# Kernel optimization log

Measured on AMD Instinct MI355X. Metric: run time of the kernel, lower is better.

Reference implementation:

```python
"""Hybrid streaming-encoder trunk: DEPTH layers of a single sandwich-normalised mixer sub-layer.

Each layer: h = RMSNorm(x); one combined input projection h @ w_in whose columns are split
among three parallel token-mixer branches (each also gets a SiLU gate path of its own width):
  A  multi-scale causal pooling mixer (PoolFormer style, windows 2/4/8/16, cumulative-sum form)
  B  differential attention (Diff-Transformer) with block-causal chunk mask and a shared
     T5 relative-position bias
  C  chunked spatial-gating MLP (gMLP) with lower-triangular 128x128 position mixing per group
Each branch is projected to D_MODEL, the three are merged by per-channel sigmoid gates computed
from h, then one output projection, RMSNorm (post), residual add.

Inputs:  x (BATCH, SEQ, D_MODEL) float32 plus per-layer parameters stacked over DEPTH and one
         relative-bias table shared by all layers.
Output:  (BATCH, SEQ, D_MODEL)
"""
import math
import jax, jax.numpy as jnp
from jax import lax

D_MODEL = 2048
BATCH = 2
SEQ = 4096
DEPTH = 4

CHUNK = 64
N_BRANCH = 3
BRANCH_W = 3 * D_MODEL // 8
D_IN = 9 * BRANCH_W
POOL_WINDOWS = (2, 4, 8, 16)
POOL_GROUPS = len(POOL_WINDOWS)
POOL_GW = BRANCH_W // POOL_GROUPS
DA_QK_DIM = 64
DA_V_DIM = 2 * DA_QK_DIM
DA_HEADS = BRANCH_W // DA_V_DIM
Q_BLOCK = 128
NUM_BUCKETS = 32
MAX_DISTANCE = 128
SGU_CHUNK = 128
SGU_GW = 128
SGU_GROUPS = BRANCH_W // SGU_GW
EPS = 1e-6
NEG_INF = -1e30


def rmsnorm(x, g):
    xf = x.astype(jnp.float32)
    y = xf * lax.rsqrt(jnp.mean(xf * xf, axis=-1, keepdims=True) + EPS)
    return (y * g.astype(jnp.float32)).astype(x.dtype)


def layernorm(x, g, b):
    xf = x.astype(jnp.float32)
    mu = jnp.mean(xf, axis=-1, keepdims=True)
    var = jnp.mean(jnp.square(xf - mu), axis=-1, keepdims=True)
    y = (xf - mu) * lax.rsqrt(var + EPS)
    return (y * g.astype(jnp.float32) + b.astype(jnp.float32)).astype(x.dtype)


def pool_mixer(xa, w, scale):
    """xa (B,S,BRANCH_W); per group g: trailing mean over POOL_WINDOWS[g] frames minus the frame."""
    B, S, _ = xa.shape
    xg = xa.reshape(B, S, POOL_GROUPS, POOL_GW).astype(jnp.float32)
    c = jnp.cumsum(xg, axis=1)
    c = jnp.concatenate([jnp.zeros_like(c[:, :1]), c], axis=1)
    t = jnp.arange(S)
    outs = []
    for g, wl in enumerate(POOL_WINDOWS):
        cg = c[:, :, g]
        upper = cg[:, 1:]
        lower = jnp.concatenate([jnp.zeros_like(cg[:, :wl - 1]), cg[:, :S + 1 - wl]], axis=1)
        count = jnp.minimum(t + 1, wl).astype(jnp.float32)[None, :, None]
        outs.append((upper - lower) / count - xg[:, :, g])
    pooled = jnp.stack(outs, axis=2).astype(xa.dtype)
    mixed = jnp.einsum('bsgc,gcd->bsgd', pooled, w)
    return mixed.reshape(B, S, BRANCH_W) * scale


def t5_bucket(rel):
    """Bidirectional T5 bucketing of rel = key_pos - query_pos."""
    half = NUM_BUCKETS // 2
    max_exact = half // 2
    n = jnp.abs(rel)
    nf = jnp.maximum(n, max_exact).astype(jnp.float32)
    large = max_exact + (jnp.log(nf / max_exact) / math.log(MAX_DISTANCE / max_exact)
                         * (half - max_exact)).astype(jnp.int32)
    large = jnp.minimum(large, half - 1)
    return jnp.where(rel > 0, half, 0) + jnp.where(n < max_exact, n, large)


def diff_attention(q, k, v, lam, subln_g, rel_bias, lambda_init):
    """q,k,v (B,S,BRANCH_W); returns (B,S,BRANCH_W)."""
    B, S, _ = q.shape
    q = q.reshape(B, S, DA_HEADS, 2, DA_QK_DIM)
    k = k.reshape(B, S, DA_HEADS, 2, DA_QK_DIM)
    v = v.reshape(B, S, DA_HEADS, DA_V_DIM)
    lamf = lam.astype(jnp.float32)
    lam_full = (jnp.exp(jnp.sum(lamf[0] * lamf[1])) - jnp.exp(jnp.sum(lamf[2] * lamf[3]))
                + lambda_init)
    n_blocks = S // Q_BLOCK
    qb = q.reshape(B, n_blocks, Q_BLOCK, DA_HEADS, 2, DA_QK_DIM).transpose(1, 0, 2, 3, 4, 5)
    k1, k2 = k[..., 0, :], k[..., 1, :]
    k_pos = jnp.arange(S)
    k_chunk = k_pos // CHUNK
    table = rel_bias.astype(jnp.float32)
    scale = DA_QK_DIM ** -0.5

    def block(args):
        qblk, bi = args
        q_pos = bi * Q_BLOCK + jnp.arange(Q_BLOCK)
        mask = k_chunk[None, :] <= (q_pos // CHUNK)[:, None]
        bias = table[t5_bucket(k_pos[None, :] - q_pos[:, None])]
        bias = bias.transpose(2, 0, 1)[None]
        s1 = jnp.einsum('bqhd,bkhd->bhqk', qblk[..., 0, :], k1).astype(jnp.float32) * scale + bias
        s2 = jnp.einsum('bqhd,bkhd->bhqk', qblk[..., 1, :], k2).astype(jnp.float32) * scale + bias
        p1 = jax.nn.softmax(jnp.where(mask, s1, NEG_INF), axis=-1)
        p2 = jax.nn.softmax(jnp.where(mask, s2, NEG_INF), axis=-1)
        attn = (p1 - lam_full * p2).astype(v.dtype)
        return jnp.einsum('bhqk,bkhd->bqhd', attn, v)

    o = lax.map(block, (qb, jnp.arange(n_blocks)))
    o = o.transpose(1, 0, 2, 3, 4).reshape(B, S, DA_HEADS, DA_V_DIM)
    o = rmsnorm(o, subln_g) * (1.0 - lambda_init)
    return o.reshape(B, S, BRANCH_W)


def spatial_gating(u, v, norm_g, norm_b, w_s, b_s):
    """u,v (B,S,BRANCH_W); v mixed over positions within 128-frame chunks, per channel group."""
    B, S, _ = u.shape
    v = layernorm(v, norm_g, norm_b)
    nc = S // SGU_CHUNK
    vc = v.reshape(B, nc, SGU_CHUNK, SGU_GROUPS, SGU_GW)
    w_m = w_s * jnp.tril(jnp.ones((SGU_CHUNK, SGU_CHUNK), w_s.dtype))
    mixed = jnp.einsum('gpq,bnqgc->bnpgc', w_m, vc) + b_s.T[None, None, :, :, None]
    return u * mixed.reshape(B, S, BRANCH_W)


def hybrid_layer(x, rel_bias, g_pre, w_in, w_gate, pool_w, pool_scale, lam, subln_g,
                 sgu_norm_g, sgu_norm_b, sgu_w, sgu_b, w_branch, w_out, g_post, lambda_init):
    B, S, D = x.shape
    h = rmsnorm(x, g_pre)
    proj = h @ w_in
    a_x, a_g, q, k, v, b_g, c_u, c_v, c_g = jnp.split(proj, 9, axis=-1)
    y_a = pool_mixer(a_x, pool_w, pool_scale) * jax.nn.silu(a_g)
    y_b = diff_attention(q, k, v, lam, subln_g, rel_bias, lambda_init) * jax.nn.silu(b_g)
    y_c = spatial_gating(jax.nn.gelu(c_u), jax.nn.gelu(c_v), sgu_norm_g, sgu_norm_b,
                         sgu_w, sgu_b) * jax.nn.silu(c_g)
    branches = jnp.stack([y_a, y_b, y_c], axis=2)
    up = jnp.einsum('bsnw,nwd->bsnd', branches, w_branch)
    gates = jax.nn.sigmoid(h @ w_gate).reshape(B, S, N_BRANCH, D)
    merged = jnp.sum(gates * up, axis=2)
    out = merged @ w_out
    return x + rmsnorm(out, g_post)


def setup_inputs(seed: int = 0) -> dict:
    key = jax.random.key(seed)
    ks = jax.random.split(key, 16)
    f32 = jnp.float32
    nrm = lambda k, shape, s: jax.random.normal(k, shape, f32) * s
    return {
        "x": nrm(ks[0], (BATCH, SEQ, D_MODEL), 1.0),
        "rel_bias": nrm(ks[1], (NUM_BUCKETS, DA_HEADS), 0.5),
        "g_pre": 1.0 + nrm(ks[2], (DEPTH, D_MODEL), 0.05),
        "w_in": nrm(ks[3], (DEPTH, D_MODEL, D_IN), D_MODEL ** -0.5),
        "w_gate": nrm(ks[4], (DEPTH, D_MODEL, N_BRANCH * D_MODEL), D_MODEL ** -0.5),
        "pool_w": nrm(ks[5], (DEPTH, POOL_GROUPS, POOL_GW, POOL_GW), POOL_GW ** -0.5),
        "pool_scale": 1.0 + nrm(ks[6], (DEPTH, BRANCH_W), 0.05),
        "lam": nrm(ks[7], (DEPTH, 4, DA_QK_DIM), 0.1),
        "subln_g": 1.0 + nrm(ks[8], (DEPTH, DA_V_DIM), 0.05),
        "sgu_norm_g": 1.0 + nrm(ks[9], (DEPTH, BRANCH_W), 0.05),
        "sgu_norm_b": nrm(ks[10], (DEPTH, BRANCH_W), 0.02),
        "sgu_w": nrm(ks[11], (DEPTH, SGU_GROUPS, SGU_CHUNK, SGU_CHUNK), SGU_CHUNK ** -0.5),
        "sgu_b": 1.0 + nrm(ks[12], (DEPTH, SGU_GROUPS, SGU_CHUNK), 0.02),
        "w_branch": nrm(ks[13], (DEPTH, N_BRANCH, BRANCH_W, D_MODEL), BRANCH_W ** -0.5),
        "w_out": nrm(ks[14], (DEPTH, D_MODEL, D_MODEL), D_MODEL ** -0.5),
        "g_post": 1.0 + nrm(ks[15], (DEPTH, D_MODEL), 0.05),
    }


def reference(x, rel_bias, g_pre, w_in, w_gate, pool_w, pool_scale, lam, subln_g,
              sgu_norm_g, sgu_norm_b, sgu_w, sgu_b, w_branch, w_out, g_post):
    for i in range(DEPTH):
        lambda_init = 0.8 - 0.6 * math.exp(-0.3 * i)
        x = hybrid_layer(x, rel_bias, g_pre[i], w_in[i], w_gate[i], pool_w[i], pool_scale[i],
                         lam[i], subln_g[i], sgu_norm_g[i], sgu_norm_b[i], sgu_w[i], sgu_b[i],
                         w_branch[i], w_out[i], g_post[i], lambda_init)
    return x
```

## Files before the change

### kernel.hip

```cpp
#include <hip/hip_runtime.h>
#include <hip/hip_cooperative_groups.h>
#include <cstdio>
#include <cstdint>
namespace cg = cooperative_groups;
#ifndef REP_MASK
#define REP_MASK 0
#endif
namespace pg8 {
#define PG8_LAS __attribute__((address_space(3)))
typedef unsigned short bf16_t;
typedef short bf16x8 __attribute__((ext_vector_type(8)));
typedef float f32x4 __attribute__((ext_vector_type(4)));
typedef unsigned u32x4 __attribute__((ext_vector_type(4)));
constexpr int BM = 256, BK = 64, HALF = 128, HTB = HALF * BK * 2  , STAGE_BYTES = 8 * HTB, NXCD = 8, WGM = 8;

__host__ __device__ __forceinline__ int lds_byte(int r, int c) { const int st = (r >> 4) * 2 + (c >> 5), rr = r & 15, cc = c & 31, ob = rr * 64 + cc * 2; return st * 1024 + (ob ^ (((ob >> 9) & 1) << 5)); }
__host__ __device__ __forceinline__ void stage_rc(int b, int& R, int& C) { const int st = b / 1024, sb = b % 1024, swz = sb ^ (((sb >> 9) & 1) << 5); R = (st >> 1) * 16 + swz / 64; C = (st & 1) * 32 + (swz % 64) / 2; }
__host__ __device__ __forceinline__ int perm32(int rho) { const int n = rho >> 4, i = rho & 15; return 8 * (i >> 2) + 4 * n + (i & 3); }

struct Unit { int pm, pn; };
struct Gemm { const bf16_t* A; const bf16_t* Bt; int M, N, K; };

struct StaticOrder {
    int nM, nN, nwg, G, c;
// ... 303 lines not shown
__device__ __forceinline__ float wave_sum(float v) {
#pragma unroll
    for (int o = 1; o < 64; o <<= 1) v += __shfl_xor(v, o);
    return v;
}
__device__ __forceinline__ float dot4(f32x4 a) { return (a.x * a.x + a.y * a.y) + (a.z * a.z + a.w * a.w); }

__device__ __forceinline__ void transpose_item(const float* W, int K, int N, bf16_t* WT, int row_off, LAS float* scr, int item, int lane) {
    const int nblk = N / 32, kb = item / nblk, nb = item % nblk, k0 = 64 * kb, n0 = 32 * nb;
#pragma unroll 8
    for (int i = 0; i < 32; ++i) { const int kk = 2 * i + (lane >> 5); scr[kk * 33 + (lane & 31)] = W[(size_t)(k0 + kk) * N + n0 + (lane & 31)]; }
    asm volatile("s_waitcnt lgkmcnt(0)" ::: "memory");
    const int c = lane & 7;
#pragma unroll
    for (int j = 0; j < 4; ++j) { const int n = (lane >> 3) + 8 * j; const LAS float* s = scr + (8 * c) * 33 + n;
        u32x4 o; o.x = cvt_pk_bf16(s[0 * 33], s[1 * 33]); o.y = cvt_pk_bf16(s[2 * 33], s[3 * 33]); o.z = cvt_pk_bf16(s[4 * 33], s[5 * 33]); o.w = cvt_pk_bf16(s[6 * 33], s[7 * 33]);
        *(u32x4*)(WT + (size_t)(row_off + n0 + n) * K + k0 + 8 * c) = o; }
    asm volatile("s_waitcnt lgkmcnt(0)" ::: "memory");
}

__device__ __forceinline__ void rms_row_to_bf16(const float* xrow, const float* g, bf16_t* orow, int lane) {
    const f32x4* xr = (const f32x4*)xrow + lane; const f32x4* gr = (const f32x4*)g + lane;
    f32x4 v[8]; float s = 0.f;
#pragma unroll
    for (int j = 0; j < 8; ++j) { v[j] = xr[64 * j]; s += dot4(v[j]); }
    const float rstd = 1.0f / sqrtf(wave_sum(s) * (1.f / DM) + EPS);
    u32x2* o8 = (u32x2*)orow + lane;
#pragma unroll
    for (int j = 0; j < 8; ++j) { const f32x4 gg = gr[64 * j]; u32x2 w; w.x = cvt_pk_bf16(v[j].x * rstd * gg.x, v[j].y * rstd * gg.y); w.y = cvt_pk_bf16(v[j].z * rstd * gg.z, v[j].w * rstd * gg.w); o8[64 * j] = w; }
}

constexpr int I_IN = 32 * 216, I_G = 32 * 192, I_B1 = 12 * 64, I_B = 3 * I_B1, I_O = 32 * 64, I_P1 = 18, I_P = 4 * I_P1, I_LAYER = I_IN + I_G + I_B + I_O + I_P;

__device__ __forceinline__ void prologue(const Params& p, LAS unsigned char* lds, int vcu, int G) {
    int tid = threadIdx.x; asm volatile("" : "+v"(tid)); const int lane = tid & 63, wave = __builtin_amdgcn_readfirstlane(tid >> 6); const int gw = vcu * NWAVES + wave, NGW = G * NWAVES;
    LAS float* scr = (LAS float*)(lds + wave * 16384);
    unsigned char* ws = p.ws;
    for (int it = gw; it < DEPTH * I_LAYER; it += NGW) {
        const int l = it / I_LAYER; int r = it - l * I_LAYER;
        bf16_t* w1t = (bf16_t*)(ws + WS_W1T + l * SZ_W1T);
        if (r < I_IN) { transpose_item(p.w_in + (size_t)l * DM * DIN, DM, DIN, w1t, 0, scr, r, lane); continue; } r -= I_IN;
        if (r < I_G) { transpose_item(p.w_gate + (size_t)l * DM * NGT, DM, NGT, w1t, DIN, scr, r, lane); continue; } r -= I_G;
        if (r < I_B) { transpose_item(p.w_branch + (size_t)l * YW * DM, YW, DM, (bf16_t*)(ws + WS_WBT + l * SZ_WBT), 0, scr, r, lane); continue; } r -= I_B;
        if (r < I_O) { transpose_item(p.w_out + (size_t)l * DM * DM, DM, DM, (bf16_t*)(ws + WS_WOT + l * SZ_WOT), 0, scr, r, lane); continue; } r -= I_O;
        { const int g = r / I_P1, rr = r - g * I_P1; transpose_item(p.pool_w + (size_t)(l * 4 + g) * 192 * 192, 192, 192, (bf16_t*)(ws + WS_WPT + l * SZ_WPT) + g * 192 * 192, 0, scr, rr, lane); }
    }
    for (int m = gw; m < M; m += NGW) rms_row_to_bf16(p.x + (size_t)m * DM, p.g_pre, (bf16_t*)(ws + WS_H) + (size_t)m * DM, lane);
}

__device__ __forceinline__ void rowpass(const float* xin, float* xout, const float* outb, const float* gpost, const float* gnext, bf16_t* H, int vcu, int G) {
    int tid = threadIdx.x; asm volatile("" : "+v"(tid)); const int lane = tid & 63, wave = __builtin_amdgcn_readfirstlane(tid >> 6); const int gw = vcu * NWAVES + wave, NGW = G * NWAVES;
    for (int m = gw; m < M; m += NGW) {
        const f32x4* o4 = (const f32x4*)(outb + (size_t)m * DM) + lane; const f32x4* x4 = (const f32x4*)(xin + (size_t)m * DM) + lane;
        f32x4* xo = (f32x4*)(xout + (size_t)m * DM) + lane; const f32x4* gp = (const f32x4*)gpost + lane;
        f32x4 o[8]; float ss = 0.f;
#pragma unroll
        for (int j = 0; j < 8; ++j) { o[j] = o4[64 * j]; ss += dot4(o[j]); }
        const float rstd = 1.0f / sqrtf(wave_sum(ss) * (1.f / DM) + EPS);
        float s2 = 0.f;
#pragma unroll
        for (int j = 0; j < 8; ++j) { const f32x4 g = gp[64 * j]; const f32x4 xv = x4[64 * j]; o[j] = xv + o[j] * rstd * g; s2 += dot4(o[j]); xo[64 * j] = o[j]; }
        if (gnext) {
            const float r2 = 1.0f / sqrtf(wave_sum(s2) * (1.f / DM) + EPS);
            const f32x4* gn = (const f32x4*)gnext + lane; u32x2* h8 = (u32x2*)(H + (size_t)m * DM) + lane;
#pragma unroll
            for (int j = 0; j < 8; ++j) { const f32x4 g = gn[64 * j]; u32x2 w; w.x = cvt_pk_bf16(o[j].x * r2 * g.x, o[j].y * r2 * g.y); w.y = cvt_pk_bf16(o[j].z * r2 * g.z, o[j].w * r2 * g.w); h8[64 * j] = w; }
        }
    }
}

__device__ __forceinline__ bf16x8 mk8(u32x4 v) { return __builtin_bit_cast(bf16x8, v); }
#define MFMA16(a, b, c) __builtin_amdgcn_mfma_f32_16x16x32_bf16((a), (b), (c), 0, 0, 0)

__device__ __forceinline__ void pool_unit(LAS unsigned char* lds, int u, const bf16_t* ax, const bf16_t* ag, const bf16_t* wpt, const float* pscale, bf16_t* y0) {
    int tid = threadIdx.x; asm volatile("" : "+v"(tid)); const int lane = tid & 63, wave = __builtin_amdgcn_readfirstlane(tid >> 6);
    const int tt = u >> 2, g = u & 3, wl = 2 << g, t0 = tt * 128;
    constexpr int POOL_RAW = 51200;
    { const bool head = ((t0 & (SEQ - 1)) == 0);
      u32x4 v[7];
#pragma unroll
      for (int i = 0; i < 7; ++i) { const int it = tid + i * NTHR, rr = it / 24, ch = it - rr * 24;
          v[i] = (u32x4){0u, 0u, 0u, 0u};
          if (it < 143 * 24 && !(head && rr < 15)) v[i] = *(const u32x4*)(ax + (size_t)(t0 - 15 + rr) * BW + g * 192 + ch * 8); }
#pragma unroll
      for (int i = 0; i < 7; ++i) { const int it = tid + i * NTHR, rr = it / 24, ch = it - rr * 24;
          if (it < 143 * 24) *(LAS u32x4*)(lds + POOL_RAW + rr * 400 + ch * 16) = v[i]; }
    }
    __syncthreads();
#pragma unroll 2
    for (int i6 = 0; i6 < 6; ++i6) { const int it = tid + i6 * NTHR;
        const int r = it / 24, ch = it - r * 24; const int ts = (t0 + r) & (SEQ - 1);
        const int cnt = (ts + 1 < wl) ? ts + 1 : wl;
        const LAS unsigned char* src = lds + POOL_RAW + (r + 15) * 400 + ch * 16;
        const u32x4 cur = *(const LAS u32x4*)src;
        const f32x4 xa = {bf_lo(cur.x), bf_hi(cur.x), bf_lo(cur.y), bf_hi(cur.y)}, xb = {bf_lo(cur.z), bf_hi(cur.z), bf_lo(cur.w), bf_hi(cur.w)};
        f32x4 sa = xa, sb = xb;
        for (int k = 1; k < cnt; ++k) { const u32x4 v = *(const LAS u32x4*)(src - k * 400);
            sa += (f32x4){bf_lo(v.x), bf_hi(v.x), bf_lo(v.y), bf_hi(v.y)}; sb += (f32x4){bf_lo(v.z), bf_hi(v.z), bf_lo(v.w), bf_hi(v.w)}; }
        const float ic = 1.0f / (float)cnt;
        sa = sa * ic - xa; sb = sb * ic - xb;
        u32x4 w; w.x = cvt_pk_bf16(sa.x, sa.y); w.y = cvt_pk_bf16(sa.z, sa.w); w.z = cvt_pk_bf16(sb.x, sb.y); w.w = cvt_pk_bf16(sb.z, sb.w);
        *(LAS u32x4*)(lds + r * 400 + ch * 16) = w;
    }
    __syncthreads();
    const int fr = lane & 15, fq = lane >> 4;
    for (int dt = wave; dt < 12; dt += 8) {
        const bf16_t* wbase = wpt + g * 192 * 192 + (16 * dt + fr) * 192 + fq * 8;
        bf16x8 wf[6];
#pragma unroll
        for (int ks = 0; ks < 6; ++ks) wf[ks] = *(const bf16x8*)(wbase + ks * 32);
        const int col = g * 192 + 16 * dt + 4 * fq;
        const f32x4 sc = *(const f32x4*)(pscale + col);
#pragma unroll 2
        for (int tt = 0; tt < 8; ++tt) {
            const int t = t0 + 16 * tt + fr;
            const u32x2 gg = *(const u32x2*)(ag + (size_t)t * BW + col);
            const LAS unsigned char* prow = lds + (16 * tt + fr) * 400 + fq * 16;
            f32x4 acc = {0.f, 0.f, 0.f, 0.f};
#pragma unroll
            for (int ks = 0; ks < 6; ++ks) { const bf16x8 pf = *(const LAS bf16x8*)(prow + ks * 64); acc = MFMA16(wf[ks], pf, acc); }
            const f32x4 v = acc * sc * (f32x4){bf_lo(gg.x), bf_hi(gg.x), bf_lo(gg.y), bf_hi(gg.y)};
            u32x2 w; w.x = cvt_pk_bf16(v.x, v.y); w.y = cvt_pk_bf16(v.z, v.w); *(u32x2*)(y0 + (size_t)t * YW + col) = w;
        }
    }
    __syncthreads();
}

typedef short v4i16s_t __attribute__((ext_vector_type(4)));
__device__ __forceinline__ s16x4 vtr_s(const LAS unsigned char* p) { return __builtin_bit_cast(s16x4, __builtin_amdgcn_ds_read_tr16_b64_v4i16((LAS v4i16s_t*)p)); }
__device__ __forceinline__ void sgu_unit(LAS unsigned char* lds, int u, const bf16_t* cu, const bf16_t* cv, const bf16_t* cgt, const float* ng, const float* nb, const float* wsf, const float* bs, bf16_t* y2) {
    int tid = threadIdx.x; asm volatile("" : "+v"(tid)); const int lane = tid & 63, wave = __builtin_amdgcn_readfirstlane(tid >> 6);
    const int ci = u / 6, g = u - 6 * ci, t0 = ci * 128;
    const int fr = lane & 15, fq = lane >> 4;
    LAS f32x2* stats = (LAS f32x2*)(lds + 36864);
#pragma unroll
    for (int i = 0; i < 4; ++i) { const int row = 16 * wave + 4 * i + fq; const u32x4* src = (const u32x4*)(cv + (size_t)(t0 + row) * BW) + fr;
        u32x4 v[6];
#pragma unroll
        for (int c = 0; c < 6; ++c) v[c] = src[16 * c];
        float s = 0.f, s2 = 0.f;
#pragma unroll
        for (int c = 0; c < 6; ++c) { const float a0 = bf_lo(v[c].x), a1 = bf_hi(v[c].x), a2 = bf_lo(v[c].y), a3 = bf_hi(v[c].y), a4 = bf_lo(v[c].z), a5 = bf_hi(v[c].z), a6 = bf_lo(v[c].w), a7 = bf_hi(v[c].w);
            s += ((a0 + a1) + (a2 + a3)) + ((a4 + a5) + (a6 + a7)); s2 += ((a0 * a0 + a1 * a1) + (a2 * a2 + a3 * a3)) + ((a4 * a4 + a5 * a5) + (a6 * a6 + a7 * a7)); }
#pragma unroll
        for (int o = 1; o < 16; o <<= 1) { s += __shfl_xor(s, o); s2 += __shfl_xor(s2, o); }
        const float mean = s * (1.f / BW); float var = s2 * (1.f / BW) - mean * mean; var = var > 0.f ? var : 0.f;
        if (fr == 0) stats[row] = (f32x2){mean, 1.0f / sqrtf(var + EPS)};
    }
    __syncthreads();
// ... 45 lines not shown
typedef short v4i16_t __attribute__((ext_vector_type(4)));
__device__ __forceinline__ s16x4 vtr(const LAS unsigned char* p) { return __builtin_bit_cast(s16x4, __builtin_amdgcn_ds_read_tr16_b64_v4i16((LAS v4i16_t*)p)); }

__device__ __forceinline__ float xmax16(float v) { auto r = __builtin_amdgcn_permlane16_swap(__float_as_uint(v), __float_as_uint(v), false, false); return fmaxf(__uint_as_float(r[0]), __uint_as_float(r[1])); }
__device__ __forceinline__ float xmax32(float v) { auto r = __builtin_amdgcn_permlane32_swap(__float_as_uint(v), __float_as_uint(v), false, false); return fmaxf(__uint_as_float(r[0]), __uint_as_float(r[1])); }
__device__ __forceinline__ void attn_unit(LAS unsigned char* lds, int bh, int qb, const bf16_t* Qs, const bf16_t* Ks, const bf16_t* Vs, const bf16_t* bg, const float* rel_bias, const float* lam, const float* subg, float lambda_init, bf16_t* y1) {
    int tid = threadIdx.x; asm volatile("" : "+v"(tid)); const int lane = tid & 63, wave = __builtin_amdgcn_readfirstlane(tid >> 6);
    const int b = bh / NH, h = bh - NH * b;
    const int fr = lane & 15, fq = lane >> 4;
    const int nt = 2 * qb + 2, jmax = 2 * qb + (wave >> 2), jnear = 2 * qb - 2;
    LAS float* tbl = (LAS float*)(lds + ATBL_OFF);
    { const int rel = tid - 256, n = rel < 0 ? -rel : rel;
      const int large = 8 + (n >= 12) + (n >= 16) + (n >= 23) + (n >= 32) + (n >= 46) + (n >= 64) + (n >= 91);
      const int bucket = (rel > 0 ? 16 : 0) + (n < 8 ? n : large);
      tbl[tid] = rel_bias[bucket * NH + h] * L2E; }
    const float c15 = rel_bias[15 * NH + h] * L2E;
    float lam_full;
    { const float a = lam[lane] * lam[64 + lane], c = lam[128 + lane] * lam[192 + lane]; lam_full = __expf(wave_sum(a)) - __expf(wave_sum(c)) + lambda_init; }
    const size_t rowbase = (size_t)b * SEQ;
    const int qpos = 128 * qb + 16 * wave + fr;
    bf16x8 qf[2][2];
    { const bf16_t* qp = Qs + (rowbase + qpos) * BW + h * 128 + fq * 8;
#pragma unroll
      for (int br = 0; br < 2; ++br)
#pragma unroll
          for (int ks = 0; ks < 2; ++ks) qf[br][ks] = *(const bf16x8*)(qp + br * 64 + ks * 32); }
    const int srow = tid >> 4, sch = tid & 15;
    const bf16_t* kg = Ks + (rowbase + srow) * BW + h * 128 + sch * 8;
    const bf16_t* vg = Vs + (rowbase + srow) * BW + h * 128 + sch * 8;
    u32x4 sk0, sk1, sv0, sv1;
    sk0 = *(const u32x4*)kg; sk1 = *(const u32x4*)(kg + 32 * BW); sv0 = *(const u32x4*)vg; sv1 = *(const u32x4*)(vg + 32 * BW);
    *(LAS u32x4*)(lds + srow * AK_STRIDE + sch * 16) = sk0; *(LAS u32x4*)(lds + (srow + 32) * AK_STRIDE + sch * 16) = sk1;
    *(LAS u32x4*)(lds + AV_OFF + srow * AV_STRIDE + sch * 16) = sv0; *(LAS u32x4*)(lds + AV_OFF + (srow + 32) * AV_STRIDE + sch * 16) = sv1;
    __syncthreads();
    f32x4 o1[8], o2[8];
#pragma unroll
    for (int d = 0; d < 8; ++d) { o1[d] = (f32x4){0.f, 0.f, 0.f, 0.f}; o2[d] = (f32x4){0.f, 0.f, 0.f, 0.f}; }
    float m1 = -1e30f, m2 = -1e30f, l1 = 0.f, l2 = 0.f;
    const float CS = 0.125f * L2E;
    const int kvoff = fr * AK_STRIDE + fq * 16;
    const int vvoff = (4 * fq + ((lane & 15) >> 2)) * AV_STRIDE + (lane & 3) * 8;
    for (int j = 0; j < nt; ++j) {
        const bool more = (j + 1 < nt);
        if (more) { const size_t adv = (size_t)(j + 1) * 64 * BW;
            sk0 = *(const u32x4*)(kg + adv); sk1 = *(const u32x4*)(kg + adv + 32 * BW); sv0 = *(const u32x4*)(vg + adv); sv1 = *(const u32x4*)(vg + adv + 32 * BW); }
        if (j <= jmax) {
            const LAS unsigned char* Kb = lds + (j & 1) * AK_BYTES + kvoff;
            const LAS unsigned char* Vb = lds + AV_OFF + (j & 1) * AV_BYTES + vvoff;
            f32x4 s1[4], s2[4];
#pragma unroll
            for (int kt = 0; kt < 4; ++kt) {
                const bf16x8 k00 = *(const LAS bf16x8*)(Kb + kt * 16 * AK_STRIDE), k01 = *(const LAS bf16x8*)(Kb + kt * 16 * AK_STRIDE + 64);
                const bf16x8 k10 = *(const LAS bf16x8*)(Kb + kt * 16 * AK_STRIDE + 128), k11 = *(const LAS bf16x8*)(Kb + kt * 16 * AK_STRIDE + 192);
                f32x4 z = {0.f, 0.f, 0.f, 0.f};
                s1[kt] = MFMA16(k00, qf[0][0], z); s1[kt] = MFMA16(k01, qf[0][1], s1[kt]);
                s2[kt] = MFMA16(k10, qf[1][0], z); s2[kt] = MFMA16(k11, qf[1][1], s2[kt]);
            }
            const bool near = (j >= jnear);
            if (near) {
                const int ib = 64 * j + 4 * fq - qpos + 256;
#pragma unroll
                for (int kt = 0; kt < 4; ++kt) {
                    const float b0 = tbl[ib + 16 * kt], b1 = tbl[ib + 16 * kt + 1], b2 = tbl[ib + 16 * kt + 2], b3 = tbl[ib + 16 * kt + 3];
                    s1[kt].x = s1[kt].x * CS + b0; s1[kt].y = s1[kt].y * CS + b1; s1[kt].z = s1[kt].z * CS + b2; s1[kt].w = s1[kt].w * CS + b3;
                    s2[kt].x = s2[kt].x * CS + b0; s2[kt].y = s2[kt].y * CS + b1; s2[kt].z = s2[kt].z * CS + b2; s2[kt].w = s2[kt].w * CS + b3;
                }
            }
            float x1 = fmaxf(fmaxf(fmaxf(s1[0].x, s1[0].y), fmaxf(s1[0].z, s1[0].w)), fmaxf(fmaxf(s1[1].x, s1[1].y), fmaxf(s1[1].z, s1[1].w)));
            x1 = fmaxf(x1, fmaxf(fmaxf(fmaxf(s1[2].x, s1[2].y), fmaxf(s1[2].z, s1[2].w)), fmaxf(fmaxf(s1[3].x, s1[3].y), fmaxf(s1[3].z, s1[3].w))));
            float x2 = fmaxf(fmaxf(fmaxf(s2[0].x, s2[0].y), fmaxf(s2[0].z, s2[0].w)), fmaxf(fmaxf(s2[1].x, s2[1].y), fmaxf(s2[1].z, s2[1].w)));
            x2 = fmaxf(x2, fmaxf(fmaxf(fmaxf(s2[2].x, s2[2].y), fmaxf(s2[2].z, s2[2].w)), fmaxf(fmaxf(s2[3].x, s2[3].y), fmaxf(s2[3].z, s2[3].w))));
            x1 = xmax16(x1); x1 = xmax32(x1); x2 = xmax16(x2); x2 = xmax32(x2);
            const float sc = near ? 1.0f : CS, cb = near ? 0.0f : c15;
            const float cand1 = x1 * sc + cb, cand2 = x2 * sc + cb;
            if (__builtin_amdgcn_ballot_w64(cand1 > m1 + 8.0f) != 0ull) { const float mn = fmaxf(m1, cand1), al = __builtin_amdgcn_exp2f(m1 - mn); m1 = mn; l1 *= al;
#pragma unroll
                for (int d = 0; d < 8; ++d) o1[d] = o1[d] * al; }
            if (__builtin_amdgcn_ballot_w64(cand2 > m2 + 8.0f) != 0ull) { const float mn = fmaxf(m2, cand2), al = __builtin_amdgcn_exp2f(m2 - mn); m2 = mn; l2 *= al;
#pragma unroll
                for (int d = 0; d < 8; ++d) o2[d] = o2[d] * al; }
            const float of1 = cb - m1, of2 = cb - m2;
            float r1 = 0.f, r2 = 0.f;
#pragma unroll
            for (int kt = 0; kt < 4; ++kt) {
                s1[kt].x = __builtin_amdgcn_exp2f(s1[kt].x * sc + of1); s1[kt].y = __builtin_amdgcn_exp2f(s1[kt].y * sc + of1); s1[kt].z = __builtin_amdgcn_exp2f(s1[kt].z * sc + of1); s1[kt].w = __builtin_amdgcn_exp2f(s1[kt].w * sc + of1);
                s2[kt].x = __builtin_amdgcn_exp2f(s2[kt].x * sc + of2); s2[kt].y = __builtin_amdgcn_exp2f(s2[kt].y * sc + of2); s2[kt].z = __builtin_amdgcn_exp2f(s2[kt].z * sc + of2); s2[kt].w = __builtin_amdgcn_exp2f(s2[kt].w * sc + of2);
                r1 += (s1[kt].x + s1[kt].y) + (s1[kt].z + s1[kt].w); r2 += (s2[kt].x + s2[kt].y) + (s2[kt].z + s2[kt].w);
            }
            l1 += r1; l2 += r2;
            bf16x8 p1[2], p2[2];
#pragma unroll
            for (int st = 0; st < 2; ++st) {
                u32x4 a; a.x = cvt_pk_bf16(s1[2 * st].x, s1[2 * st].y); a.y = cvt_pk_bf16(s1[2 * st].z, s1[2 * st].w); a.z = cvt_pk_bf16(s1[2 * st + 1].x, s1[2 * st + 1].y); a.w = cvt_pk_bf16(s1[2 * st + 1].z, s1[2 * st + 1].w);
                u32x4 c; c.x = cvt_pk_bf16(s2[2 * st].x, s2[2 * st].y); c.y = cvt_pk_bf16(s2[2 * st].z, s2[2 * st].w); c.z = cvt_pk_bf16(s2[2 * st + 1].x, s2[2 * st + 1].y); c.w = cvt_pk_bf16(s2[2 * st + 1].z, s2[2 * st + 1].w);
                p1[st] = mk8(a); p2[st] = mk8(c);
            }
#pragma unroll
            for (int d = 0; d < 8; ++d)
#pragma unroll
                for (int st = 0; st < 2; ++st) {
                    const s16x4 lo = vtr(Vb + (32 * st) * AV_STRIDE + d * 32), hi = vtr(Vb + (32 * st + 16) * AV_STRIDE + d * 32);
                    const bf16x8 vf = (bf16x8){lo[0], lo[1], lo[2], lo[3], hi[0], hi[1], hi[2], hi[3]};
                    o1[d] = MFMA16(vf, p1[st], o1[d]); o2[d] = MFMA16(vf, p2[st], o2[d]);
                }
        }
        if (more) { const int bo = ((j + 1) & 1);
            *(LAS u32x4*)(lds + bo * AK_BYTES + srow * AK_STRIDE + sch * 16) = sk0; *(LAS u32x4*)(lds + bo * AK_BYTES + (srow + 32) * AK_STRIDE + sch * 16) = sk1;
            *(LAS u32x4*)(lds + AV_OFF + bo * AV_BYTES + srow * AV_STRIDE + sch * 16) = sv0; *(LAS u32x4*)(lds + AV_OFF + bo * AV_BYTES + (srow + 32) * AV_STRIDE + sch * 16) = sv1; }
        __syncthreads();
    }
    l1 += __shfl_xor(l1, 16); l1 += __shfl_xor(l1, 32); l2 += __shfl_xor(l2, 16); l2 += __shfl_xor(l2, 32);
    const float i1 = 1.0f / l1, i2 = lam_full / l2;
    float ss = 0.f;
#pragma unroll
    for (int d = 0; d < 8; ++d) { o1[d] = o1[d] * i1 - o2[d] * i2; ss += dot4(o1[d]); }
    ss += __shfl_xor(ss, 16); ss += __shfl_xor(ss, 32);
    const float rs = (1.0f / sqrtf(ss * (1.f / 128.f) + EPS)) * (1.0f - lambda_init);
    const size_t t = rowbase + qpos;
#pragma unroll
    for (int d = 0; d < 8; ++d) { const int dv = 16 * d + 4 * fq; const int col = h * 128 + dv;
        const f32x4 sg = *(const f32x4*)(subg + dv); const u32x2 gg = *(const u32x2*)(bg + t * BW + col);
        const f32x4 v = o1[d] * rs * sg * (f32x4){bf_lo(gg.x), bf_hi(gg.x), bf_lo(gg.y), bf_hi(gg.y)};
        u32x2 w; w.x = cvt_pk_bf16(v.x, v.y); w.y = cvt_pk_bf16(v.z, v.w); *(u32x2*)(y1 + t * YW + col) = w; }
}

#define XB_TMO      128
#define XB_XCNT(j)  (256  + 64 * (j))
#define XB_XSUB(j)  (1280 + 64 * (j))
#define XB_XGEN(j)  (2304 + 64 * (j))
#define XB_TOP      3328
#define XB_TOPGEN   3392
#define XCD_BAR_WORDS 3456
#define XB_SPIN_CAP (1u << 18)

__device__ __forceinline__ unsigned xb_ld(unsigned* p)              { return __hip_atomic_load(p, __ATOMIC_RELAXED, __HIP_MEMORY_SCOPE_AGENT); }
__device__ __forceinline__ unsigned xb_add(unsigned* p, unsigned v) { return __hip_atomic_fetch_add(p, v, __ATOMIC_RELAXED, __HIP_MEMORY_SCOPE_AGENT); }
__device__ __forceinline__ unsigned xb_xcc_id() { return (unsigned)__builtin_amdgcn_s_getreg((3 << 11) | 20) & 0xFu; }
#define XB_SPIN(cond, bar) do { unsigned _sp = 0; while (cond) { __builtin_amdgcn_s_sleep(1); \
    if ((++_sp & 255u) == 0u) { if (xb_ld(&(bar)[XB_TMO])) break; if (_sp > XB_SPIN_CAP) { atomicAdd(&(bar)[XB_TMO], 1u); break; } } } } while (0)

struct XcdBarrier {
    unsigned* bar; unsigned x;
    volatile LAS unsigned* st;
// ... 47 lines not shown
    __syncthreads();
}

#define GSYNC() do { xcd_barrier(xb); if (REP_MASK & 16) xcd_barrier(xb); } while (0)
constexpr int MISC_OFF = 131072 + 256;
constexpr int QCTR_WORD = 4096;
#ifndef DEFER_REDUNDANT
#define DEFER_REDUNDANT 1
#endif
#ifndef DEFER_FIRST
#define DEFER_FIRST 0
#endif
#ifndef DEFER_COLS
#define DEFER_COLS 0
#endif
struct DeferOrder { int idx; __device__ bool next(int i, pg8::Unit& u) const { if (i > 0 || idx < 0 || idx >= 96) return false; u.pm = idx & 31; u.pn = 48 + (idx >> 5); return true; }
    __device__ __forceinline__ void a_ready(const pg8::Unit&) const {} __device__ __forceinline__ void done(const pg8::Unit&) const {} };

__global__ void __launch_bounds__(NTHR) mega_fwd(Params p) {
    extern __shared__ __attribute__((aligned(16))) unsigned char lds_raw[];
    cg::grid_group grid = cg::this_grid();
    LAS unsigned char* lds = (LAS unsigned char*)lds_raw;
    const int G = gridDim.x, bx = blockIdx.x;
    const int vcu = (G % 8 == 0) ? (bx % 8) * (G / 8) + bx / 8 : bx;
    unsigned char* ws = p.ws;
    bf16_t* H = (bf16_t*)(ws + WS_H); bf16_t* PROJ = (bf16_t*)(ws + WS_PROJ); bf16_t* GATES = (bf16_t*)(ws + WS_GATES); bf16_t* Y = (bf16_t*)(ws + WS_Y);
    bf16_t* MERGED = (bf16_t*)(ws + WS_MERGED); float* OUTB = (float*)(ws + WS_OUT);
    const size_t SEC = (size_t)M * BW;

    unsigned* barw = (unsigned*)ws;
    { int t0 = threadIdx.x; if (bx == 0) { for (int i = t0; i < XCD_BAR_WORDS; i += NTHR) barw[i] = 0u; if (t0 < DEPTH) barw[QCTR_WORD + 64 * t0] = (unsigned)G; }
      if (t0 < 4) ((volatile LAS unsigned*)(lds + MISC_OFF))[t0] = 0u; }
    __syncthreads();
    prologue(p, lds, vcu, G);
    grid.sync();
    XcdBarrier xb = xcd_barrier_post(barw, (volatile LAS unsigned*)(lds + MISC_OFF));

    for (int l = 0; l < DEPTH; ++l) {
        const float lambda_init = 0.8f - 0.6f * __expf(-0.3f * (float)l);
#ifndef NO_G1
        for (int rep = 0; rep < ((REP_MASK & 4) ? 2 : 1); ++rep)
        { pg8::Gemm g{H, (const bf16_t*)(ws + WS_W1T + l * SZ_W1T), M, N1, DM}; pg8::StaticOrder S; S.init(M, N1 - (DEFER_REDUNDANT ? 0 : DEFER_COLS), G, bx);
          pg8::EpiG1 E{PROJ, GATES};
          pg8::gemm_phase<pg8::EpiG1, pg8::StaticOrder, true, true>(lds, g, S, E); }
#endif
        GSYNC();
        {
          for (int rep = 0; rep < ((REP_MASK & 1) ? 2 : 1); ++rep)
          for (int r = 0;; ++r) { const int u = r * G + ((r & 1) ? (G - 1 - vcu) : vcu); if (u >= 384) break;
              attn_unit(lds, u % 12, 31 - u / 12, PROJ + 2 * SEC, PROJ + 3 * SEC, PROJ + 4 * SEC, PROJ + 5 * SEC, p.rel_bias, p.lam + l * 256, p.subln_g + l * 128, lambda_init, Y + BW); }
          if (G == 256) {
              for (int rep = 0; rep < ((REP_MASK & 2) ? 2 : 1); ++rep)
#pragma unroll 1
              for (int r = 0; r < 4; ++r) { const int st = (r < 2) ? 64 : (r == 2 ? 96 : 160), off = (r == 0) ? 0 : (r == 1 ? 192 : (r == 2 ? 384 : 544));
                  if (vcu < st) continue; const int j = off + (vcu - st);
                  if (j < 384) sgu_unit(lds, j, PROJ + 6 * SEC, PROJ + 7 * SEC, PROJ + 8 * SEC, p.sgu_ng + l * BW, p.sgu_nb + l * BW, p.sgu_w + (size_t)l * 6 * 128 * 128, p.sgu_b + l * 6 * 128, Y + 2 * BW);
                  else pool_unit(lds, j - 384, PROJ, PROJ + SEC, (const bf16_t*)(ws + WS_WPT + l * SZ_WPT), p.pool_scale + l * BW, Y); }
          } else {
              for (int j = vcu; j < 640; j += G) {
                  if (j < 384) sgu_unit(lds, j, PROJ + 6 * SEC, PROJ + 7 * SEC, PROJ + 8 * SEC, p.sgu_ng + l * BW, p.sgu_nb + l * BW, p.sgu_w + (size_t)l * 6 * 128 * 128, p.sgu_b + l * 6 * 128, Y + 2 * BW);
                  else pool_unit(lds, j - 384, PROJ, PROJ + SEC, (const bf16_t*)(ws + WS_WPT + l * SZ_WPT), p.pool_scale + l * BW, Y); }
          }
        }
        GSYNC();
#ifndef NO_G2
        for (int rep = 0; rep < ((REP_MASK & 8) ? 2 : 1); ++rep)
        { pg8::Gemm g{Y, (const bf16_t*)(ws + WS_WBT + l * SZ_WBT), M, DM, YW}; pg8::StaticOrder S; S.init(M, DM, G, bx);
          pg8::EpiG2h E{GATES, MERGED};
          pg8::gemm_phase<pg8::EpiG2h, pg8::StaticOrder, true, true>(lds, g, S, E); }
#endif
        GSYNC();
#ifndef NO_G3
        for (int rep = 0; rep < ((REP_MASK & 8) ? 2 : 1); ++rep)
        { pg8::Gemm g{MERGED, (const bf16_t*)(ws + WS_WOT + l * SZ_WOT), M, DM, DM}; pg8::StaticOrder S; S.init(M, DM, G, bx);
          pg8::EpiG3 E{OUTB};
          pg8::gemm_phase<pg8::EpiG3, pg8::StaticOrder, true, true>(lds, g, S, E); }
#endif
        GSYNC();
        rowpass(l == 0 ? p.x : p.out, p.out, OUTB, p.g_post + l * DM, (l + 1 < DEPTH) ? p.g_pre + (l + 1) * DM : nullptr, H, vcu, G);
        if (l + 1 < DEPTH) GSYNC();
    }
}

extern "C" void kernel_launch(void* const* d_in, const int* in_sizes, int n_in, void* d_out, int out_size, void* d_ws, size_t ws_size, hipStream_t stream) {
    static int grid = 0;
    if (grid == 0) {
        if (n_in != 16 || in_sizes[0] != M * DM || out_size != M * DM || ws_size < WS_END) { fprintf(stderr, "kernel_launch: unexpected shapes / workspace (%zu < %zu); nothing launched\n", ws_size, (size_t)WS_END); grid = -1; return; }
        int dev = 0, cus = 0, per_cu = 0;
        hipGetDevice(&dev); hipDeviceGetAttribute(&cus, hipDeviceAttributeMultiprocessorCount, dev);
        if (hipFuncSetAttribute((const void*)mega_fwd, hipFuncAttributeMaxDynamicSharedMemorySize, LDS_BYTES) != hipSuccess) { fprintf(stderr, "kernel_launch: hipFuncSetAttribute failed\n"); grid = -1; return; }
        if (hipOccupancyMaxActiveBlocksPerMultiprocessor(&per_cu, (const void*)mega_fwd, NTHR, LDS_BYTES) != hipSuccess || per_cu < 1) { fprintf(stderr, "kernel_launch: occupancy query failed (%d)\n", per_cu); (void)hipGetLastError(); per_cu = 1; }
        grid = cus * per_cu;
    }
    if (grid < 0) return;
    Params p{};
// ... 9 lines not shown
```

Measured before the change: 3.461 ms.

## Restructure attention KV pipelining, rebalance mixer scheduling, prefetch pool gates, split prologue

```diff
diff --git a/kernel.hip b/kernel.hip
--- a/kernel.hip
+++ b/kernel.hip
@@ -359,20 +359,24 @@
 
 constexpr int I_IN = 32 * 216, I_G = 32 * 192, I_B1 = 12 * 64, I_B = 3 * I_B1, I_O = 32 * 64, I_P1 = 18, I_P = 4 * I_P1, I_LAYER = I_IN + I_G + I_B + I_O + I_P;
 
-__device__ __forceinline__ void prologue(const Params& p, LAS unsigned char* lds, int vcu, int G) {
-    int tid = threadIdx.x; asm volatile("" : "+v"(tid)); const int lane = tid & 63, wave = __builtin_amdgcn_readfirstlane(tid >> 6); const int gw = vcu * NWAVES + wave, NGW = G * NWAVES;
+__device__ __forceinline__ void convert_layer(const Params& p, int l, LAS unsigned char* lds, int gw0, int NGW) {
+    int tid = threadIdx.x; asm volatile("" : "+v"(tid)); const int lane = tid & 63, wave = __builtin_amdgcn_readfirstlane(tid >> 6); const int gw = gw0 + wave;
     LAS float* scr = (LAS float*)(lds + wave * 16384);
     unsigned char* ws = p.ws;
-    for (int it = gw; it < DEPTH * I_LAYER; it += NGW) {
-        const int l = it / I_LAYER; int r = it - l * I_LAYER;
-        bf16_t* w1t = (bf16_t*)(ws + WS_W1T + l * SZ_W1T);
+    bf16_t* w1t = (bf16_t*)(ws + WS_W1T + l * SZ_W1T);
+    for (int it = gw; it < I_LAYER; it += NGW) {
+        int r = it;
         if (r < I_IN) { transpose_item(p.w_in + (size_t)l * DM * DIN, DM, DIN, w1t, 0, scr, r, lane); continue; } r -= I_IN;
         if (r < I_G) { transpose_item(p.w_gate + (size_t)l * DM * NGT, DM, NGT, w1t, DIN, scr, r, lane); continue; } r -= I_G;
         if (r < I_B) { transpose_item(p.w_branch + (size_t)l * YW * DM, YW, DM, (bf16_t*)(ws + WS_WBT + l * SZ_WBT), 0, scr, r, lane); continue; } r -= I_B;
         if (r < I_O) { transpose_item(p.w_out + (size_t)l * DM * DM, DM, DM, (bf16_t*)(ws + WS_WOT + l * SZ_WOT), 0, scr, r, lane); continue; } r -= I_O;
         { const int g = r / I_P1, rr = r - g * I_P1; transpose_item(p.pool_w + (size_t)(l * 4 + g) * 192 * 192, 192, 192, (bf16_t*)(ws + WS_WPT + l * SZ_WPT) + g * 192 * 192, 0, scr, rr, lane); }
     }
-    for (int m = gw; m < M; m += NGW) rms_row_to_bf16(p.x + (size_t)m * DM, p.g_pre, (bf16_t*)(ws + WS_H) + (size_t)m * DM, lane);
+}
+__device__ __forceinline__ void prologue(const Params& p, LAS unsigned char* lds, int vcu, int G, int nlayers) {
+    for (int l = 0; l < nlayers; ++l) convert_layer(p, l, lds, vcu * NWAVES, G * NWAVES);
+    int tid = threadIdx.x; asm volatile("" : "+v"(tid)); const int lane = tid & 63, wave = __builtin_amdgcn_readfirstlane(tid >> 6); const int gw = vcu * NWAVES + wave, NGW = G * NWAVES;
+    for (int m = gw; m < M; m += NGW) rms_row_to_bf16(p.x + (size_t)m * DM, p.g_pre, (bf16_t*)(p.ws + WS_H) + (size_t)m * DM, lane);
 }
 
 __device__ __forceinline__ void rowpass(const float* xin, float* xout, const float* outb, const float* gpost, const float* gnext, bf16_t* H, int vcu, int G) {
@@ -438,10 +442,13 @@
         for (int ks = 0; ks < 6; ++ks) wf[ks] = *(const bf16x8*)(wbase + ks * 32);
         const int col = g * 192 + 16 * dt + 4 * fq;
         const f32x4 sc = *(const f32x4*)(pscale + col);
-#pragma unroll 2
+        u32x2 gg8[8];
+#pragma unroll
+        for (int tt = 0; tt < 8; ++tt) gg8[tt] = *(const u32x2*)(ag + (size_t)(t0 + 16 * tt + fr) * BW + col);
+#pragma unroll
         for (int tt = 0; tt < 8; ++tt) {
             const int t = t0 + 16 * tt + fr;
-            const u32x2 gg = *(const u32x2*)(ag + (size_t)t * BW + col);
+            const u32x2 gg = gg8[tt];
             const LAS unsigned char* prow = lds + (16 * tt + fr) * 400 + fq * 16;
             f32x4 acc = {0.f, 0.f, 0.f, 0.f};
 #pragma unroll
@@ -553,7 +560,15 @@
     sk0 = *(const u32x4*)kg; sk1 = *(const u32x4*)(kg + 32 * BW); sv0 = *(const u32x4*)vg; sv1 = *(const u32x4*)(vg + 32 * BW);
     *(LAS u32x4*)(lds + srow * AK_STRIDE + sch * 16) = sk0; *(LAS u32x4*)(lds + (srow + 32) * AK_STRIDE + sch * 16) = sk1;
     *(LAS u32x4*)(lds + AV_OFF + srow * AV_STRIDE + sch * 16) = sv0; *(LAS u32x4*)(lds + AV_OFF + (srow + 32) * AV_STRIDE + sch * 16) = sv1;
-    __syncthreads();
+    { const size_t adv = (size_t)64 * BW;
+      sk0 = *(const u32x4*)(kg + adv); sk1 = *(const u32x4*)(kg + adv + 32 * BW); sv0 = *(const u32x4*)(vg + adv); sv1 = *(const u32x4*)(vg + adv + 32 * BW); }
+#define A_BAR() do { asm volatile("s_waitcnt lgkmcnt(0)" ::: "memory"); __builtin_amdgcn_s_barrier(); asm volatile("" ::: "memory"); } while (0)
+#define A_STAGE(jj) do { if ((jj) + 1 < nt) { const int bo = (((jj) + 1) & 1); \
+        *(LAS u32x4*)(lds + bo * AK_BYTES + srow * AK_STRIDE + sch * 16) = sk0; *(LAS u32x4*)(lds + bo * AK_BYTES + (srow + 32) * AK_STRIDE + sch * 16) = sk1; \
+        *(LAS u32x4*)(lds + AV_OFF + bo * AV_BYTES + srow * AV_STRIDE + sch * 16) = sv0; *(LAS u32x4*)(lds + AV_OFF + bo * AV_BYTES + (srow + 32) * AV_STRIDE + sch * 16) = sv1; \
+        if ((jj) + 2 < nt) { const size_t adv = (size_t)((jj) + 2) * 64 * BW; \
+            sk0 = *(const u32x4*)(kg + adv); sk1 = *(const u32x4*)(kg + adv + 32 * BW); sv0 = *(const u32x4*)(vg + adv); sv1 = *(const u32x4*)(vg + adv + 32 * BW); } } } while (0)
+    A_BAR();
     f32x4 o1[8], o2[8];
 #pragma unroll
     for (int d = 0; d < 8; ++d) { o1[d] = (f32x4){0.f, 0.f, 0.f, 0.f}; o2[d] = (f32x4){0.f, 0.f, 0.f, 0.f}; }
@@ -561,13 +576,12 @@
     const float CS = 0.125f * L2E;
     const int kvoff = fr * AK_STRIDE + fq * 16;
     const int vvoff = (4 * fq + ((lane & 15) >> 2)) * AV_STRIDE + (lane & 3) * 8;
+    const int half = wave >> 2;
+    if (half) A_BAR();
     for (int j = 0; j < nt; ++j) {
-        const bool more = (j + 1 < nt);
-        if (more) { const size_t adv = (size_t)(j + 1) * 64 * BW;
-            sk0 = *(const u32x4*)(kg + adv); sk1 = *(const u32x4*)(kg + adv + 32 * BW); sv0 = *(const u32x4*)(vg + adv); sv1 = *(const u32x4*)(vg + adv + 32 * BW); }
+        bf16x8 p1[2], p2[2];
         if (j <= jmax) {
             const LAS unsigned char* Kb = lds + (j & 1) * AK_BYTES + kvoff;
-            const LAS unsigned char* Vb = lds + AV_OFF + (j & 1) * AV_BYTES + vvoff;
             f32x4 s1[4], s2[4];
 #pragma unroll
             for (int kt = 0; kt < 4; ++kt) {
@@ -609,13 +623,18 @@
                 r1 += (s1[kt].x + s1[kt].y) + (s1[kt].z + s1[kt].w); r2 += (s2[kt].x + s2[kt].y) + (s2[kt].z + s2[kt].w);
             }
             l1 += r1; l2 += r2;
-            bf16x8 p1[2], p2[2];
 #pragma unroll
             for (int st = 0; st < 2; ++st) {
                 u32x4 a; a.x = cvt_pk_bf16(s1[2 * st].x, s1[2 * st].y); a.y = cvt_pk_bf16(s1[2 * st].z, s1[2 * st].w); a.z = cvt_pk_bf16(s1[2 * st + 1].x, s1[2 * st + 1].y); a.w = cvt_pk_bf16(s1[2 * st + 1].z, s1[2 * st + 1].w);
                 u32x4 c; c.x = cvt_pk_bf16(s2[2 * st].x, s2[2 * st].y); c.y = cvt_pk_bf16(s2[2 * st].z, s2[2 * st].w); c.z = cvt_pk_bf16(s2[2 * st + 1].x, s2[2 * st + 1].y); c.w = cvt_pk_bf16(s2[2 * st + 1].z, s2[2 * st + 1].w);
                 p1[st] = mk8(a); p2[st] = mk8(c);
             }
+        }
+        if (half) A_STAGE(j);
+        A_BAR();
+        if (j <= jmax) {
+            const LAS unsigned char* Vb = lds + AV_OFF + (j & 1) * AV_BYTES + vvoff;
+            __builtin_amdgcn_s_setprio(1);
 #pragma unroll
             for (int d = 0; d < 8; ++d)
 #pragma unroll
@@ -624,12 +643,14 @@
                     const bf16x8 vf = (bf16x8){lo[0], lo[1], lo[2], lo[3], hi[0], hi[1], hi[2], hi[3]};
                     o1[d] = MFMA16(vf, p1[st], o1[d]); o2[d] = MFMA16(vf, p2[st], o2[d]);
                 }
+            __builtin_amdgcn_s_setprio(0);
         }
-        if (more) { const int bo = ((j + 1) & 1);
-            *(LAS u32x4*)(lds + bo * AK_BYTES + srow * AK_STRIDE + sch * 16) = sk0; *(LAS u32x4*)(lds + bo * AK_BYTES + (srow + 32) * AK_STRIDE + sch * 16) = sk1;
-            *(LAS u32x4*)(lds + AV_OFF + bo * AV_BYTES + srow * AV_STRIDE + sch * 16) = sv0; *(LAS u32x4*)(lds + AV_OFF + bo * AV_BYTES + (srow + 32) * AV_STRIDE + sch * 16) = sv1; }
-        __syncthreads();
-    }
+        if (!half) A_STAGE(j);
+        A_BAR();
+    }
+    if (!half) A_BAR();
+#undef A_BAR
+#undef A_STAGE
     l1 += __shfl_xor(l1, 16); l1 += __shfl_xor(l1, 32); l2 += __shfl_xor(l2, 16); l2 += __shfl_xor(l2, 32);
     const float i1 = 1.0f / l1, i2 = lam_full / l2;
     float ss = 0.f;
@@ -743,7 +764,8 @@
     { int t0 = threadIdx.x; if (bx == 0) { for (int i = t0; i < XCD_BAR_WORDS; i += NTHR) barw[i] = 0u; if (t0 < DEPTH) barw[QCTR_WORD + 64 * t0] = (unsigned)G; }
       if (t0 < 4) ((volatile LAS unsigned*)(lds + MISC_OFF))[t0] = 0u; }
     __syncthreads();
-    prologue(p, lds, vcu, G);
+    const bool shadow = false;
+    prologue(p, lds, vcu, G, shadow ? 1 : DEPTH);
     grid.sync();
     XcdBarrier xb = xcd_barrier_post(barw, (volatile LAS unsigned*)(lds + MISC_OFF));
 
@@ -754,24 +776,28 @@
         { pg8::Gemm g{H, (const bf16_t*)(ws + WS_W1T + l * SZ_W1T), M, N1, DM}; pg8::StaticOrder S; S.init(M, N1 - (DEFER_REDUNDANT ? 0 : DEFER_COLS), G, bx);
           pg8::EpiG1 E{PROJ, GATES};
           pg8::gemm_phase<pg8::EpiG1, pg8::StaticOrder, true, true>(lds, g, S, E); }
+        if (shadow && l + 1 < DEPTH && bx >= 96) convert_layer(p, l + 1, lds, (bx - 96) * NWAVES, 160 * NWAVES);
 #endif
         GSYNC();
         {
-          for (int rep = 0; rep < ((REP_MASK & 1) ? 2 : 1); ++rep)
-          for (int r = 0;; ++r) { const int u = r * G + ((r & 1) ? (G - 1 - vcu) : vcu); if (u >= 384) break;
-              attn_unit(lds, u % 12, 31 - u / 12, PROJ + 2 * SEC, PROJ + 3 * SEC, PROJ + 4 * SEC, PROJ + 5 * SEC, p.rel_bias, p.lam + l * 256, p.subln_g + l * 128, lambda_init, Y + BW); }
+#define ATTN_U(bh_, qb_) attn_unit(lds, (bh_), (qb_), PROJ + 2 * SEC, PROJ + 3 * SEC, PROJ + 4 * SEC, PROJ + 5 * SEC, p.rel_bias, p.lam + l * 256, p.subln_g + l * 128, lambda_init, Y + BW)
+#define MIX_U(j_) do { const int jj_ = (j_); if (jj_ < 384) sgu_unit(lds, jj_, PROJ + 6 * SEC, PROJ + 7 * SEC, PROJ + 8 * SEC, p.sgu_ng + l * BW, p.sgu_nb + l * BW, p.sgu_w + (size_t)l * 6 * 128 * 128, p.sgu_b + l * 6 * 128, Y + 2 * BW); \
+                         else pool_unit(lds, jj_ - 384, PROJ, PROJ + SEC, (const bf16_t*)(ws + WS_WPT + l * SZ_WPT), p.pool_scale + l * BW, Y); } while (0)
           if (G == 256) {
-              for (int rep = 0; rep < ((REP_MASK & 2) ? 2 : 1); ++rep)
+              const int x = vcu >> 5, lc = vcu & 31, k3 = 3 * (x >> 1), odd = x & 1;
+              ATTN_U(k3 + (odd ? 2 : 0), 31 - lc);
+              if (lc >= 16) { const int jh = 31 - lc; ATTN_U(k3 + 1, odd ? 30 - 2 * jh : 31 - 2 * jh); }
+              const int hf = lc >> 4, d = hf ? lc - 16 : 15 - lc;
+              int pre = 0, n = 0;
+              for (int dd = 0; dd <= d; ++dd) { pre += n; n = (dd < 2) ? 5 : (dd < 5) ? 4 : (dd < 8) ? 3 : (dd < 11) ? 2 : (dd < 14) ? 1 : 0; }
 #pragma unroll 1
-              for (int r = 0; r < 4; ++r) { const int st = (r < 2) ? 64 : (r == 2 ? 96 : 160), off = (r == 0) ? 0 : (r == 1 ? 192 : (r == 2 ? 384 : 544));
-                  if (vcu < st) continue; const int j = off + (vcu - st);
-                  if (j < 384) sgu_unit(lds, j, PROJ + 6 * SEC, PROJ + 7 * SEC, PROJ + 8 * SEC, p.sgu_ng + l * BW, p.sgu_nb + l * BW, p.sgu_w + (size_t)l * 6 * 128 * 128, p.sgu_b + l * 6 * 128, Y + 2 * BW);
-                  else pool_unit(lds, j - 384, PROJ, PROJ + SEC, (const bf16_t*)(ws + WS_WPT + l * SZ_WPT), p.pool_scale + l * BW, Y); }
+              for (int i = 0; i < n; ++i) { const int j = 80 * x + 40 * hf + pre + i; MIX_U((j & 7) * 80 + (j >> 3)); }
           } else {
-              for (int j = vcu; j < 640; j += G) {
-                  if (j < 384) sgu_unit(lds, j, PROJ + 6 * SEC, PROJ + 7 * SEC, PROJ + 8 * SEC, p.sgu_ng + l * BW, p.sgu_nb + l * BW, p.sgu_w + (size_t)l * 6 * 128 * 128, p.sgu_b + l * 6 * 128, Y + 2 * BW);
-                  else pool_unit(lds, j - 384, PROJ, PROJ + SEC, (const bf16_t*)(ws + WS_WPT + l * SZ_WPT), p.pool_scale + l * BW, Y); }
+              for (int r = 0;; ++r) { const int u = r * G + ((r & 1) ? (G - 1 - vcu) : vcu); if (u >= 384) break; ATTN_U(u % 12, 31 - u / 12); }
+              for (int j = vcu; j < 640; j += G) MIX_U(j);
           }
+#undef ATTN_U
+#undef MIX_U
         }
         GSYNC();
 #ifndef NO_G2
```

Result: faster. 3.391 ms (-2.0%).
